# Performance work log

Measured on AMD Instinct MI355X. Metric: run time of the kernel, lower is better.

## Reference

```python
"""Hybrid decoder trunk: DEPTH layers of parallel head-group token mixing plus a squared-ReLU MLP.

Each layer:
  h = RMSNorm(x); one combined input projection h @ w_in is partitioned into
    - MoBA block-sparse attention group (6 heads x 128, rotary, learned top-3 block choice + own causal block)
    - differential attention group (6 heads, q/k split in two 64-dim halves, rotary, learned lambda, per-head RMSNorm)
    - gMLP spatial gating group (4 channel groups x 128, causal 128x128 position mixing inside 128-position chunks)
  group outputs are concatenated (768 + 768 + 512 = D_MODEL) and mapped by one output projection, residual add;
  then RMSNorm -> squared-ReLU MLP (hidden 4*D_MODEL) -> residual add.
A final RMSNorm is applied to the residual stream.
Input x: (BATCH, SEQ, D_MODEL) float32. Output: (BATCH, SEQ, D_MODEL).
"""
import math
import jax, jax.numpy as jnp
from jax import lax

D_MODEL = 2048
BATCH = 1
SEQ = 8192
DEPTH = 4

HEAD_DIM = 128
MOBA_HEADS = 6
DIFF_HEADS = 6
SGU_GROUPS = 4
SGU_GROUP_DIM = HEAD_DIM
MOBA_WIDTH = MOBA_HEADS * HEAD_DIM
DIFF_WIDTH = DIFF_HEADS * HEAD_DIM
SGU_WIDTH = SGU_GROUPS * SGU_GROUP_DIM
DIFF_QK_DIM = HEAD_DIM // 2
MOBA_BLOCK = 256
MOBA_TOPK = 3
MOBA_Q_CHUNK = 64
ATTN_Q_BLOCK = 128
SGU_CHUNK = 128
D_FF = 4 * D_MODEL
ROPE_THETA = 10000.0
EPS = 1e-6
IN_WIDTH = 3 * MOBA_WIDTH + 3 * DIFF_WIDTH + 2 * SGU_WIDTH
IN_SPLITS = [MOBA_WIDTH, 2 * MOBA_WIDTH, 3 * MOBA_WIDTH,
             3 * MOBA_WIDTH + DIFF_WIDTH, 3 * MOBA_WIDTH + 2 * DIFF_WIDTH,
             3 * MOBA_WIDTH + 3 * DIFF_WIDTH, 3 * MOBA_WIDTH + 3 * DIFF_WIDTH + SGU_WIDTH]


def rms_norm(x, g):
    xf = x.astype(jnp.float32)
    y = xf * lax.rsqrt(jnp.mean(xf * xf, axis=-1, keepdims=True) + EPS)
    return (y * g.astype(jnp.float32)).astype(x.dtype)


def rope_tables(seq, dim):
    inv = 1.0 / (ROPE_THETA ** (jnp.arange(0, dim, 2, dtype=jnp.float32) / dim))
    ang = jnp.arange(seq, dtype=jnp.float32)[:, None] * inv[None, :]
    return jnp.cos(ang), jnp.sin(ang)


def apply_rope(x, cos, sin):
    half = x.shape[-1] // 2
    bshape = (1, x.shape[1]) + (1,) * (x.ndim - 3) + (half,)
    c = cos.reshape(bshape)
    s = sin.reshape(bshape)
    xf = x.astype(jnp.float32)
    x1, x2 = xf[..., :half], xf[..., half:]
    return jnp.concatenate([x1 * c - x2 * s, x2 * c + x1 * s], axis=-1).astype(x.dtype)


def moba_attention(q, k, v, cos, sin):
    B, S, H, Dh = q.shape
    q = apply_rope(q, cos, sin)
    k = apply_rope(k, cos, sin)
    n_blk = -(-S // MOBA_BLOCK)
    s_pad = n_blk * MOBA_BLOCK
    pad = ((0, 0), (0, 0), (0, s_pad - S), (0, 0))
    q = jnp.pad(q.transpose(0, 2, 1, 3), pad)
    k = jnp.pad(k.transpose(0, 2, 1, 3), pad)
    v = jnp.pad(v.transpose(0, 2, 1, 3), pad)
    kb = k.reshape(B, H, n_blk, MOBA_BLOCK, Dh)
    vb = v.reshape(B, H, n_blk, MOBA_BLOCK, Dh)
    k_mean = jnp.mean(kb.astype(jnp.float32), axis=3)
    scale = Dh ** -0.5
    k_sel = min(MOBA_TOPK, n_blk)
    n_chunks = s_pad // MOBA_Q_CHUNK
    qc = q.reshape(B, H, n_chunks, MOBA_Q_CHUNK, Dh).transpose(2, 0, 1, 3, 4)
    bi = jnp.arange(B)[:, None, None, None]
    hi = jnp.arange(H)[None, :, None, None]
    blk_ids = jnp.arange(n_blk)

    def chunk_fn(args):
        q_c, c = args
        q_start = c * MOBA_Q_CHUNK
        own = q_start // MOBA_BLOCK
        gate = jnp.einsum('bhqd,bhnd->bhqn', q_c.astype(jnp.float32), k_mean)
        gate = jnp.where(blk_ids[None, None, None, :] < own, gate, -jnp.inf)
        _, sel = lax.top_k(gate, k_sel)
        sel_valid = jnp.arange(k_sel) < own
        k_g = kb[bi, hi, sel]
        v_g = vb[bi, hi, sel]
        s_sel = jnp.einsum('bhqd,bhqkld->bhqkl', q_c, k_g).astype(jnp.float32) * scale
        s_sel = jnp.where(sel_valid[None, None, None, :, None], s_sel, -jnp.inf)
        s_sel = s_sel.reshape(B, H, MOBA_Q_CHUNK, k_sel * MOBA_BLOCK)
        k_own = lax.dynamic_slice_in_dim(kb, own, 1, axis=2)[:, :, 0]
        v_own = lax.dynamic_slice_in_dim(vb, own, 1, axis=2)[:, :, 0]
        s_own = jnp.einsum('bhqd,bhld->bhql', q_c, k_own).astype(jnp.float32) * scale
        q_pos = q_start + jnp.arange(MOBA_Q_CHUNK)
        k_pos = own * MOBA_BLOCK + jnp.arange(MOBA_BLOCK)
        s_own = jnp.where(k_pos[None, :] <= q_pos[:, None], s_own, -jnp.inf)
        p = jax.nn.softmax(jnp.concatenate([s_sel, s_own], axis=-1), axis=-1).astype(v.dtype)
        p_sel = p[..., :k_sel * MOBA_BLOCK].reshape(B, H, MOBA_Q_CHUNK, k_sel, MOBA_BLOCK)
        p_own = p[..., k_sel * MOBA_BLOCK:]
        return (jnp.einsum('bhqkl,bhqkld->bhqd', p_sel, v_g)
                + jnp.einsum('bhql,bhld->bhqd', p_own, v_own))

    out = lax.map(chunk_fn, (qc, jnp.arange(n_chunks)))
    out = out.transpose(1, 2, 0, 3, 4).reshape(B, H, s_pad, Dh)[:, :, :S]
    return out.transpose(0, 2, 1, 3)


def diff_attention(q, k, v, lam_params, subln_g, lambda_init, cos, sin):
    B, S, H, _, dq = q.shape
    q = apply_rope(q, cos, sin)
    k = apply_rope(k, cos, sin)
    lp = lam_params.astype(jnp.float32)
    lam = jnp.exp(jnp.sum(lp[0] * lp[1])) - jnp.exp(jnp.sum(lp[2] * lp[3])) + lambda_init
    scale = dq ** -0.5
    nqb = S // ATTN_Q_BLOCK
    qb = q.reshape(B, nqb, ATTN_Q_BLOCK, H, 2, dq).transpose(1, 0, 2, 3, 4, 5)
    k_pos = jnp.arange(S)

    def block_fn(args):
        q_blk, i = args
        s = jnp.einsum('bqhcd,bkhcd->bhcqk', q_blk, k).astype(jnp.float32) * scale
        q_pos = i * ATTN_Q_BLOCK + jnp.arange(ATTN_Q_BLOCK)
        s = jnp.where(k_pos[None, :] <= q_pos[:, None], s, -jnp.inf)
        p = jax.nn.softmax(s, axis=-1)
        a = p[:, :, 0] - lam * p[:, :, 1]
        return jnp.einsum('bhqk,bkhd->bqhd', a.astype(v.dtype), v)

    o = lax.map(block_fn, (qb, jnp.arange(nqb)))
    o = o.transpose(1, 0, 2, 3, 4).reshape(B, S, H, v.shape[-1])
    return rms_norm(o, subln_g) * (1.0 - lambda_init)


def spatial_gating(u, v, ln_g, ln_b, w_s, b_s):
    B, S, G, C = v.shape
    vf = v.astype(jnp.float32)
    mu = jnp.mean(vf, axis=-1, keepdims=True)
    var = jnp.mean(jnp.square(vf - mu), axis=-1, keepdims=True)
    vn = ((vf - mu) * lax.rsqrt(var + EPS) * ln_g.astype(jnp.float32) + ln_b.astype(jnp.float32)).astype(v.dtype)
    nc = S // SGU_CHUNK
    vn = vn.reshape(B, nc, SGU_CHUNK, G, C)
    tri = jnp.tril(jnp.ones((SGU_CHUNK, SGU_CHUNK), dtype=bool))
    w = jnp.where(tri[None], w_s, jnp.zeros_like(w_s))
    mixed = jnp.einsum('gts,bnsgc->bntgc', w, vn) + b_s.T[None, None, :, :, None]
    return u * mixed.reshape(B, S, G, C)


def setup_inputs(seed: int = 0) -> dict:
    key = jax.random.key(seed)
    ks = jax.random.split(key, 14)
    f32 = jnp.float32

    def nrm(k, shape, scale):
        return jax.random.normal(k, shape, f32) * scale

    return {
        'x': nrm(ks[0], (BATCH, SEQ, D_MODEL), 1.0),
        'attn_norm_g': 1.0 + nrm(ks[1], (DEPTH, D_MODEL), 0.02),
        'w_in': nrm(ks[2], (DEPTH, D_MODEL, IN_WIDTH), D_MODEL ** -0.5),
        'diff_lambda': nrm(ks[3], (DEPTH, 4, DIFF_QK_DIM), 0.1),
        'diff_subln_g': 1.0 + nrm(ks[4], (DEPTH, HEAD_DIM), 0.02),
        'sgu_ln_g': 1.0 + nrm(ks[5], (DEPTH, SGU_GROUPS, SGU_GROUP_DIM), 0.02),
        'sgu_ln_b': nrm(ks[6], (DEPTH, SGU_GROUPS, SGU_GROUP_DIM), 0.02),
        'sgu_w': nrm(ks[7], (DEPTH, SGU_GROUPS, SGU_CHUNK, SGU_CHUNK), SGU_CHUNK ** -0.5),
        'sgu_b': 1.0 + nrm(ks[8], (DEPTH, SGU_GROUPS, SGU_CHUNK), 0.1),
        'w_out': nrm(ks[9], (DEPTH, D_MODEL, D_MODEL), D_MODEL ** -0.5),
        'mlp_norm_g': 1.0 + nrm(ks[10], (DEPTH, D_MODEL), 0.02),
        'w_mlp_in': nrm(ks[11], (DEPTH, D_MODEL, D_FF), D_MODEL ** -0.5),
        'w_mlp_out': nrm(ks[12], (DEPTH, D_FF, D_MODEL), D_FF ** -0.5),
        'final_norm_g': 1.0 + nrm(ks[13], (D_MODEL,), 0.02),
    }


def reference(x, attn_norm_g, w_in, diff_lambda, diff_subln_g, sgu_ln_g, sgu_ln_b,
              sgu_w, sgu_b, w_out, mlp_norm_g, w_mlp_in, w_mlp_out, final_norm_g):
    B, S, _ = x.shape
    cos_m, sin_m = rope_tables(S, HEAD_DIM)
    cos_d, sin_d = rope_tables(S, DIFF_QK_DIM)
    for l in range(DEPTH):
        lambda_init = 0.8 - 0.6 * math.exp(-0.3 * l)
        h = rms_norm(x, attn_norm_g[l])
        proj = h @ w_in[l]
        mq, mk, mv, dq, dk, dv, su, sv = jnp.split(proj, IN_SPLITS, axis=-1)
        moba_o = moba_attention(mq.reshape(B, S, MOBA_HEADS, HEAD_DIM),
                                mk.reshape(B, S, MOBA_HEADS, HEAD_DIM),
                                mv.reshape(B, S, MOBA_HEADS, HEAD_DIM), cos_m, sin_m)
        diff_o = diff_attention(dq.reshape(B, S, DIFF_HEADS, 2, DIFF_QK_DIM),
                                dk.reshape(B, S, DIFF_HEADS, 2, DIFF_QK_DIM),
                                dv.reshape(B, S, DIFF_HEADS, HEAD_DIM),
                                diff_lambda[l], diff_subln_g[l], lambda_init, cos_d, sin_d)
        sgu_o = spatial_gating(jax.nn.gelu(su).reshape(B, S, SGU_GROUPS, SGU_GROUP_DIM),
                               jax.nn.gelu(sv).reshape(B, S, SGU_GROUPS, SGU_GROUP_DIM),
                               sgu_ln_g[l], sgu_ln_b[l], sgu_w[l], sgu_b[l])
        mix = jnp.concatenate([moba_o.reshape(B, S, MOBA_WIDTH),
                               diff_o.reshape(B, S, DIFF_WIDTH),
                               sgu_o.reshape(B, S, SGU_WIDTH)], axis=-1)
        x = x + mix @ w_out[l]
        h = rms_norm(x, mlp_norm_g[l])
        x = x + jnp.square(jax.nn.relu(h @ w_mlp_in[l])) @ w_mlp_out[l]
    return rms_norm(x, final_norm_g)
```

## Files before the change

kernel.hip:

```cpp
#include <hip/hip_runtime.h>
#include <hip/hip_cooperative_groups.h>
#include <cstdio>
#include <cstdint>
namespace cg = cooperative_groups;

namespace pg8 {
#define PG8_LAS __attribute__((address_space(3)))
typedef unsigned short bf16_t;
typedef short bf16x8 __attribute__((ext_vector_type(8)));
typedef float f32x4 __attribute__((ext_vector_type(4)));
typedef unsigned u32x4 __attribute__((ext_vector_type(4)));
typedef unsigned u32x2 __attribute__((ext_vector_type(2)));
constexpr int BM = 256, BK = 64, HALF = 128, HTB = HALF * BK * 2  , STAGE_BYTES = 8 * HTB, NXCD = 8, WGM = 8;

__host__ __device__ __forceinline__ int lds_byte(int r, int c) { const int st = (r >> 4) * 2 + (c >> 5), rr = r & 15, cc = c & 31, ob = rr * 64 + cc * 2; return st * 1024 + (ob ^ (((ob >> 9) & 1) << 5)); }
__host__ __device__ __forceinline__ void stage_rc(int b, int& R, int& C) { const int st = b / 1024, sb = b % 1024, swz = sb ^ (((sb >> 9) & 1) << 5); R = (st >> 1) * 16 + swz / 64; C = (st & 1) * 32 + (swz % 64) / 2; }
__host__ __device__ __forceinline__ int perm32(int rho) { const int n = rho >> 4, i = rho & 15; return 8 * (i >> 2) + 4 * n + (i & 3); }

struct Unit { int pm, pn, ui; };
struct Gemm { const bf16_t* A; const bf16_t* Bt; int M, N, K; };

struct StaticOrder {
    int nM, nN, nwg, G, c;
    __host__ __device__ void init(int M, int N, int G_, int c_) { nM = M / BM; nN = N / BM; nwg = nM * nN; G = G_; c = c_; }
// ... 240 lines not shown
    float* out; unsigned char* ws;
};

__device__ __forceinline__ void transpose_item(const float* W, int K, int N, bf16* WT, LAS float* scr, int item, int lane, const float* gk) {
    const int nblk = N / 32, kb = item / nblk, nb = item % nblk, k0 = 64 * kb, n0 = 32 * nb;
    float wv[32];
#pragma unroll
    for (int i = 0; i < 32; ++i) { const int kk = 2 * i + (lane >> 5); wv[i] = W[(size_t)(k0 + kk) * N + n0 + (lane & 31)]; }
    if (gk) {
#pragma unroll
        for (int i = 0; i < 32; ++i) wv[i] *= gk[k0 + 2 * i + (lane >> 5)];
    }
#pragma unroll
    for (int i = 0; i < 32; ++i) { const int kk = 2 * i + (lane >> 5); scr[kk * 33 + (lane & 31)] = wv[i]; }
    asm volatile("s_waitcnt lgkmcnt(0)" ::: "memory");
    const int c = lane & 7;
#pragma unroll
    for (int j = 0; j < 4; ++j) { const int n = (lane >> 3) + 8 * j; const LAS float* s = scr + (8 * c) * 33 + n;
        u32x4 o; o.x = pk2(s[0 * 33], s[1 * 33]); o.y = pk2(s[2 * 33], s[3 * 33]); o.z = pk2(s[4 * 33], s[5 * 33]); o.w = pk2(s[6 * 33], s[7 * 33]);
        *(u32x4*)(WT + (size_t)(n0 + n) * K + k0 + 8 * c) = o; }
    asm volatile("s_waitcnt lgkmcnt(0)" ::: "memory");
}

constexpr int NU_ATT = 192 + 384, NU_ALL = NU_ATT + 256;
__device__ __forceinline__ float unit_cost(int u) { return u < 192 ? 4.0f * (float)((u & 31) + 1) : (u < NU_ATT ? 1.7f * (float)(((u - 192) & 63) + 1) : 0.5f); }

constexpr int W_I_IN = (DM / 64) * (INW / 32), W_I_OUT = (DM / 64) * (DM / 32), W_I_1 = (DM / 64) * (DFF / 32), W_I_2 = (DFF / 64) * (DM / 32);
constexpr int W_PER_LAYER = W_I_IN + W_I_OUT + W_I_1 + W_I_2;
constexpr int FILL_UNITS = 256;
constexpr int W_REM = W_PER_LAYER - FILL_UNITS * 32;
__device__ __forceinline__ void convert_item(const Params& p, int l, int r, LAS float* scr, int lane) {
    if (r < W_I_IN) { transpose_item(p.w_in + (size_t)l * DM * INW, DM, INW, (bf16*)(p.ws + WS_WIN) + (size_t)l * INW * DM, scr, r, lane, p.attn_g + (size_t)l * DM); return; } r -= W_I_IN;
    if (r < W_I_OUT) { transpose_item(p.w_out + (size_t)l * DM * DM, DM, DM, (bf16*)(p.ws + WS_WOUT) + (size_t)l * DM * DM, scr, r, lane, nullptr); return; } r -= W_I_OUT;
    if (r < W_I_1) { transpose_item(p.w1 + (size_t)l * DM * DFF, DM, DFF, (bf16*)(p.ws + WS_W1) + (size_t)l * DFF * DM, scr, r, lane, p.mlp_g + (size_t)l * DM); return; } r -= W_I_1;
    transpose_item(p.w2 + (size_t)l * DFF * DM, DFF, DM, (bf16*)(p.ws + WS_W2) + (size_t)l * DM * DFF, scr, r, lane, nullptr);
}
__device__ __forceinline__ void fill_convert(const Params& p, int l, LAS unsigned char* lds, unsigned* ctr) {
    const int tid = tid_opaque(), lane = tid & 63, wave = tid >> 6;
    volatile LAS int* misc = (volatile LAS int*)(lds + LDS_MISC);
    LAS float* scr = (LAS float*)(lds + wave * 16384);
    for (;;) {
        if (tid == 0) misc[2] = (int)atomicAdd(ctr, 1u);
        __syncthreads();
        const int u = misc[2];
        __syncthreads();
        if (u >= FILL_UNITS) break;
        for (int k = 0; k < 4; ++k) convert_item(p, l, u * 32 + wave * 4 + k, scr, lane);
    }
}
__device__ __forceinline__ void phase_weights(const Params& p, LAS unsigned char* lds) {
    const int tid = tid_opaque(), lane = tid & 63, wave = tid >> 6;
    LAS float* scr = (LAS float*)(lds + wave * 16384);
    const int gw = blockIdx.x * NWAVES + wave, NGW = gridDim.x * NWAVES;
    for (int it = gw; it < W_PER_LAYER + (DEPTH - 1) * W_REM; it += NGW) {
        if (it < W_PER_LAYER) convert_item(p, 0, it, scr, lane);
        else { const int k = it - W_PER_LAYER; convert_item(p, 1 + k / W_REM, FILL_UNITS * 32 + k % W_REM, scr, lane); }
    }
    if (blockIdx.x == 0) {
        unsigned* ctl = (unsigned*)(p.ws + WS_CTL);
        if (tid < 64) ctl[tid] = 0u;
        int* order = (int*)(p.ws + WS_ORDER);
        for (int u = tid; u < NU_ALL; u += NTHR) {
            const float cu = unit_cost(u); int rank = 0;
            for (int j = 0; j < NU_ALL; ++j) { const float cj = unit_cost(j); rank += (cj > cu || (cj == cu && j < u)) ? 1 : 0; }
            order[rank] = u;
        }
    }
}

__device__ __forceinline__ void phase_x0(const float* X, bf16* XB, float* SS0) {
    const int tid = tid_opaque(), lane = tid & 63, wave = tid >> 6;
    const int gw = blockIdx.x * NWAVES + wave, NGW = gridDim.x * NWAVES;
    for (int m = gw; m < SEQ; m += NGW) {
        const f32x4* xr = (const f32x4*)(X + (size_t)m * DM) + lane;
        f32x4 v[8]; float s = 0.f;
#pragma unroll
        for (int j = 0; j < 8; ++j) { v[j] = xr[64 * j]; s += (v[j].x * v[j].x + v[j].y * v[j].y) + (v[j].z * v[j].z + v[j].w * v[j].w); }
        s = wave_sum(s, lane);
        if (lane < 32) SS0[(size_t)m * 32 + lane] = lane == 0 ? s : 0.f;
        u32x2* o8 = (u32x2*)(XB + (size_t)m * DM) + lane;
#pragma unroll
        for (int j = 0; j < 8; ++j) { u32x2 w; w.x = pk2(v[j].x, v[j].y); w.y = pk2(v[j].z, v[j].w); o8[64 * j] = w; }
    }
}
__device__ __forceinline__ void phase_norm_f32(const bf16* X, const float* g, const float* SS, float* O) {
    const int tid = tid_opaque(), lane = tid & 63, wave = tid >> 6;
    const int gw = blockIdx.x * NWAVES + wave, NGW = gridDim.x * NWAVES;
// ... 147 lines not shown
            const float u = gelu_t(__uint_as_float(((unsigned)ur[i]) << 16));
            const float o = u * (acc[i] + br[i]);
            mix[tok * DM + 1536 + g * 128 + c] = (bf16)(pk2(o, 0.f) & 0xffffu);
        }
    }
}

constexpr int KT_BYTES = 16384, VT_BYTES = 16384;
constexpr int ABUF = KT_BYTES + VT_BYTES;
constexpr float LOG2E = 1.4426950408889634f;

__device__ __forceinline__ void tile_dma(LAS unsigned char* slot, const bf16* proj, const bf16* vt, int kcol, int hh, int kbase, int wave, int lane) {
#pragma unroll
    for (int i = 0; i < 2; ++i) { const int c = i * 8 + wave, row = 4 * c + (lane >> 4), g = (lane & 15) ^ (row & 15);
        __builtin_amdgcn_global_load_lds((const unsigned*)(proj + (size_t)(kbase + row) * INW + kcol + g * 8), (LAS unsigned*)(slot + c * 1024), 16, 0, 0); }
#pragma unroll
    for (int i = 0; i < 2; ++i) { const int c = i * 8 + wave, row = 8 * c + (lane >> 3), g = (lane & 7) ^ ((row >> 1) & 7);
        __builtin_amdgcn_global_load_lds((const unsigned*)(vt + ((size_t)hh * 128 + row) * SEQ + kbase + g * 8), (LAS unsigned*)(slot + KT_BYTES + c * 1024), 16, 0, 0); }
}

#define TOP3_INSERT(v, n) do { if ((v) > v0 || ((v) == v0 && (n) < i0)) { v2 = v1; i2 = i1; v1 = v0; i1 = i0; v0 = (v); i0 = (n); } \
    else if ((v) > v1 || ((v) == v1 && (n) < i1)) { v2 = v1; i2 = i1; v1 = (v); i1 = (n); } \
    else if ((v) > v2 || ((v) == v2 && (n) < i2)) { v2 = (v); i2 = (n); } } while (0)
template <int MODE>
__device__ __forceinline__ void attn_unit(const Params& p, int layer, int h, int qb, LAS unsigned char* lds, float lam, float lam_init) {
    constexpr int NKS = MODE == 0 ? 8 : 4;
    const int tid = tid_opaque(), lane = tid & 63, wave = __builtin_amdgcn_readfirstlane(tid >> 6), r = lane & 31, hf = lane >> 5;
    const int grp = wave >> 2;
    const bf16* proj = (const bf16*)(p.ws + WS_PROJ);
    const bf16* vt = (const bf16*)(p.ws + WS_VT);
    bf16* mix = (bf16*)(p.ws + WS_MIX);
    int wrow0, ntiles, qcol, kcol, kc0, hh; float scale;
    if (MODE == 0) { wrow0 = qb * 256 + 32 * wave; ntiles = 4 * (qb + 1); qcol = C_MQ + h * 128; kcol = C_MK + h * 128; kc0 = 0; hh = h; scale = 0.08838834764831845f * LOG2E; }
    else { wrow0 = qb * 128 + 32 * (wave & 3); ntiles = 2 * (qb + 1); qcol = C_DQ + h * 128 + grp * 64; kcol = C_DK + h * 128; kc0 = grp * 64; hh = 6 + h; scale = 0.125f * LOG2E; }
    const int q = wrow0 + r;
    bf16x8 qf[NKS];
#pragma unroll
    for (int ks = 0; ks < NKS; ++ks) qf[ks] = *(const bf16x8*)(proj + (size_t)q * INW + qcol + 16 * ks + 8 * hf);
    unsigned selmask = 0xffffffffu;
    if (MODE == 0) {
        const int own = qb;
        selmask = 1u << own;
        if (own > 0) {
            f32x16 gt;
#pragma unroll
            for (int i = 0; i < 16; ++i) gt[i] = 0.f;
            const float* kmg = (const float*)(p.ws + WS_KM) + ((size_t)h * 32 + r) * 128 + 8 * hf;
#pragma unroll
            for (int ks = 0; ks < 8; ++ks) {
                const f32x4 a0 = *(const f32x4*)(kmg + 16 * ks), a1 = *(const f32x4*)(kmg + 16 * ks + 4);
                u32x4 hi; hi.x = pk2(a0.x, a0.y); hi.y = pk2(a0.z, a0.w); hi.z = pk2(a1.x, a1.y); hi.w = pk2(a1.z, a1.w);
                u32x4 lo; lo.x = pk2(a0.x - bf_lo(hi.x), a0.y - bf_hi(hi.x)); lo.y = pk2(a0.z - bf_lo(hi.y), a0.w - bf_hi(hi.y));
                lo.z = pk2(a1.x - bf_lo(hi.z), a1.y - bf_hi(hi.z)); lo.w = pk2(a1.z - bf_lo(hi.w), a1.w - bf_hi(hi.w));
                gt = MFMA32(__builtin_bit_cast(bf16x8, hi), qf[ks], gt);
                gt = MFMA32(__builtin_bit_cast(bf16x8, lo), qf[ks], gt);
            }
            float v0 = -INFINITY, v1 = -INFINITY, v2 = -INFINITY; int i0 = 64, i1 = 64, i2 = 64;
#pragma unroll
            for (int i = 0; i < 16; ++i) { const int n = crow(i, hf); if (n < own) TOP3_INSERT(gt[i], n); }
            const float pv0 = shx(v0, 32, lane), pv1 = shx(v1, 32, lane), pv2 = shx(v2, 32, lane);
            const int pi0 = shxi(i0, 32, lane), pi1 = shxi(i1, 32, lane), pi2 = shxi(i2, 32, lane);
            if (pi0 < 64) TOP3_INSERT(pv0, pi0);
            if (pi1 < 64) TOP3_INSERT(pv1, pi1);
            if (pi2 < 64) TOP3_INSERT(pv2, pi2);
            if (i0 < 64) selmask |= 1u << i0;
            if (i1 < 64) selmask |= 1u << i1;
            if (i2 < 64) selmask |= 1u << i2;
        }
    }
    f32x16 o[4];
#pragma unroll
    for (int d = 0; d < 4; ++d)
#pragma unroll
        for (int i = 0; i < 16; ++i) o[d][i] = 0.f;
    float m = -1e30f, l = 0.f;
    bf16x8 pf[4];
#pragma unroll
    for (int k = 0; k < 4; ++k) pf[k] = (bf16x8){0, 0, 0, 0, 0, 0, 0, 0};
    bool prev_on = false;
    tile_dma(lds, proj, vt, kcol, hh, 0, wave, lane);
    const unsigned ck = (unsigned)(r * 256 + 16 * ((r & 15) ^ hf));
    const unsigned cv = (unsigned)(KT_BYTES + r * 128 + 16 * (((r >> 1) & 7) ^ hf));
    asm volatile("s_waitcnt vmcnt(0)" ::: "memory");
    __syncthreads();
#define ATTN_BACK(vbuf) do { _Pragma("unroll") for (int k2 = 0; k2 < 2; ++k2) { bf16x8 vf_[2][4]; \
        _Pragma("unroll") for (int kk = 0; kk < 2; ++kk) { _Pragma("unroll") for (int d = 0; d < 4; ++d) { \
            const unsigned x_ = ((vbuf) + cv) ^ (unsigned)(32 * (2 * k2 + kk)); \
            vf_[kk][d] = *(const LAS bf16x8*)(lds + x_ + 4096 * d); } } \
        __builtin_amdgcn_sched_barrier(0); \
        _Pragma("unroll") for (int kk = 0; kk < 2; ++kk) { _Pragma("unroll") for (int d = 0; d < 4; ++d) o[d] = MFMA32(vf_[kk][d], pf[2 * k2 + kk], o[d]); } } } while (0)
    int slot = 0;
    for (int t = 0; t < ntiles; ++t) {
        const int kbase = t * 64;
        const unsigned buf = (unsigned)(slot * ABUF);
        const unsigned bufp = (unsigned)((slot == 0 ? 2 : slot - 1) * ABUF);
        const int nslot = slot == 2 ? 0 : slot + 1;
        if (t + 1 < ntiles) tile_dma(lds + nslot * ABUF, proj, vt, kcol, hh, kbase + 64, wave, lane);
        if (grp == 1 && prev_on) ATTN_BACK(bufp);
        bool lane_on = true;
        if (MODE == 0) lane_on = (selmask >> (t >> 2)) & 1u;
        const bool wave_on = (kbase <= wrow0 + 31) && (__builtin_amdgcn_ballot_w64(lane_on) != 0ull);
        if (wave_on) {
            f32x16 s[2];
#pragma unroll
            for (int b = 0; b < 2; ++b) {
#pragma unroll
                for (int i = 0; i < 16; ++i) s[b][i] = 0.f;
                bf16x8 kf[NKS];
#pragma unroll
                for (int ks = 0; ks < NKS; ++ks) kf[ks] = *(const LAS bf16x8*)(lds + ((buf + 8192u * b + ck) ^ (unsigned)(2 * kc0 + 32 * ks)));
                __builtin_amdgcn_sched_barrier(0);
#pragma unroll
                for (int ks = 0; ks < NKS; ++ks) s[b] = MFMA32(kf[ks], qf[ks], s[b]);
            }
            const bool diag = (kbase + 63 > wrow0);
            float mx = -INFINITY;
            bool lane_off = false;
            if (diag) {
                asm volatile("" ::: "memory");
#pragma unroll
                for (int b = 0; b < 2; ++b)
#pragma unroll
                    for (int i = 0; i < 16; ++i) {
                        const int key = kbase + 32 * b + crow(i, hf);
                        const bool ok = lane_on && (key <= q);
                        s[b][i] = ok ? s[b][i] : -INFINITY;
                        mx = fmaxf(mx, s[b][i]);
                    }
            } else {
#pragma unroll
                for (int b = 0; b < 2; ++b)
#pragma unroll
                    for (int i = 0; i < 16; ++i) mx = fmaxf(mx, s[b][i]);
                if (MODE == 0) { lane_off = !lane_on; mx = lane_on ? mx : -INFINITY; }
            }
            mx = fmaxf(mx, shx32(mx, lane));
            const float mn = fmaxf(m, mx);
            const float alpha = __builtin_amdgcn_exp2f((m - mn) * scale);
            const float mns = lane_off ? INFINITY : mn * scale;
            float ls = 0.f;
#pragma unroll
            for (int b = 0; b < 2; ++b)
#pragma unroll
                for (int i = 0; i < 16; ++i) { const float pv = __builtin_amdgcn_exp2f(s[b][i] * scale - mns); s[b][i] = pv; ls += pv; }
            l = l * alpha + ls;
            if (__builtin_amdgcn_ballot_w64(mn != m) != 0ull) {
#pragma unroll
                for (int d = 0; d < 4; ++d)
#pragma unroll
                    for (int i = 0; i < 16; ++i) o[d][i] *= alpha;
            }
            m = mn;
#pragma unroll
            for (int b = 0; b < 2; ++b)
#pragma unroll
                for (int ss = 0; ss < 2; ++ss) {
                    u32x4 pu;
                    pu.x = pk2(s[b][8 * ss + 0], s[b][8 * ss + 1]); pu.y = pk2(s[b][8 * ss + 2], s[b][8 * ss + 3]);
                    pu.z = pk2(s[b][8 * ss + 4], s[b][8 * ss + 5]); pu.w = pk2(s[b][8 * ss + 6], s[b][8 * ss + 7]);
                    pf[2 * b + ss] = __builtin_bit_cast(bf16x8, pu);
                }
            if (grp == 0) ATTN_BACK(buf);
        }
        prev_on = wave_on;
        slot = nslot;
        asm volatile("s_waitcnt vmcnt(0)" ::: "memory");
        __syncthreads();
    }
    if (grp == 1 && prev_on) { const unsigned bufp = (unsigned)((slot == 0 ? 2 : slot - 1) * ABUF); ATTN_BACK(bufp); }
#undef ATTN_BACK
    const float lt = l + shx(l, 32, lane);
    const float inv = 1.f / lt;
    if (MODE == 0) {
#pragma unroll
        for (int d = 0; d < 4; ++d)
#pragma unroll
            for (int g4 = 0; g4 < 4; ++g4) {
                u32x2 w; w.x = pk2(o[d][4 * g4] * inv, o[d][4 * g4 + 1] * inv); w.y = pk2(o[d][4 * g4 + 2] * inv, o[d][4 * g4 + 3] * inv);
                *(u32x2*)(mix + (size_t)q * DM + h * 128 + 32 * d + 8 * g4 + 4 * hf) = w;
            }
    } else {
        __syncthreads();
        LAS float* ex = (LAS float*)lds;
        const int wi = wave & 3;
        if (wave >= 4) {
#pragma unroll
            for (int d = 0; d < 4; ++d)
#pragma unroll
                for (int i = 0; i < 16; ++i) ex[(wi * 64 + d * 16 + i) * 64 + lane] = o[d][i] * inv;
        }
        __syncthreads();
        if (wave < 4) {
            int ly = layer; asm volatile("" : "+s"(ly));
            float c08 = 0.8f, c06 = 0.6f; asm volatile("" : "+s"(c08), "+s"(c06));
            const float lin = c08 - c06 * __expf(-0.3f * (float)ly);
            const float* lp = p.diff_lambda + (size_t)ly * 256;
            const float la = wave_sum(lp[lane] * lp[64 + lane], lane), lb = wave_sum(lp[128 + lane] * lp[192 + lane], lane);
            const float lamv = __expf(la) - __expf(lb) + lin, oml = 1.f - lin;
            float ss = 0.f;
#pragma unroll
            for (int d = 0; d < 4; ++d) {
#pragma unroll
                for (int i = 0; i < 16; ++i) { const float v = o[d][i] * inv - lamv * ex[(wi * 64 + d * 16 + i) * 64 + lane]; o[d][i] = v; ss += v * v; }
                __builtin_amdgcn_sched_barrier(0);
            }
            ss += shx(ss, 32, lane);
            const float rs = rsqrtf(ss * (1.f / 128.f) + EPS) * oml;
            const float* sg = p.subln_g + (size_t)layer * 128;
#pragma unroll
            for (int d = 0; d < 4; ++d)
#pragma unroll
                for (int g4 = 0; g4 < 4; ++g4) {
                    const int dv = 32 * d + 8 * g4 + 4 * hf;
                    const f32x4 gg = *(const f32x4*)(sg + dv);
                    u32x2 w; w.x = pk2(o[d][4 * g4] * rs * gg.x, o[d][4 * g4 + 1] * rs * gg.y); w.y = pk2(o[d][4 * g4 + 2] * rs * gg.z, o[d][4 * g4 + 3] * rs * gg.w);
                    *(u32x2*)(mix + (size_t)q * DM + 768 + h * 128 + dv) = w;
                }
        }
        __syncthreads();
    }
}

__device__ __forceinline__ void phase_attn(const Params& p, int layer, LAS unsigned char* lds) {
    const int tid = tid_opaque();
    volatile LAS int* misc = (volatile LAS int*)(lds + LDS_MISC);
    const float lam = 0.f, lam_init = 0.f;
    unsigned* ctr = (unsigned*)(p.ws + WS_CTL) + layer;
    const int* order = (const int*)(p.ws + WS_ORDER);
    for (;;) {
        if (tid == 0) misc[0] = (int)atomicAdd(ctr, 1u);
        __syncthreads();
        const int idx = misc[0];
        __syncthreads();
        if (idx >= NU_ALL) break;
        const int u = order[idx];
        if (u < 192) attn_unit<0>(p, layer, u >> 5, u & 31, lds, lam, lam_init);
        else if (u < NU_ATT) { const int v = u - 192; attn_unit<1>(p, layer, v >> 6, v & 63, lds, lam, lam_init); }
        else sgu_item(p, layer, u - NU_ATT);
    }
}

#define XB_TMO      128
#define XB_XCNT(j)  (256  + 64 * (j))
#define XB_XSUB(j)  (1280 + 64 * (j))
#define XB_XGEN(j)  (2304 + 64 * (j))
#define XB_TOP      3328
#define XB_TOPGEN   3392
#define XCD_BAR_WORDS 3456
#define XB_SPIN_CAP (1u << 18)

__device__ __forceinline__ unsigned xb_ld(unsigned* p)              { return __hip_atomic_load(p, __ATOMIC_RELAXED, __HIP_MEMORY_SCOPE_AGENT); }
__device__ __forceinline__ unsigned xb_add(unsigned* p, unsigned v) { return __hip_atomic_fetch_add(p, v, __ATOMIC_RELAXED, __HIP_MEMORY_SCOPE_AGENT); }
__device__ __forceinline__ unsigned xb_xcc_id() { return (unsigned)__builtin_amdgcn_s_getreg((3 << 11) | 20) & 0xFu; }
#define XB_SPIN(cond, bar) do { unsigned _sp = 0; while (cond) { __builtin_amdgcn_s_sleep(1); \
    if ((++_sp & 255u) == 0u) { if (xb_ld(&(bar)[XB_TMO])) break; if (_sp > XB_SPIN_CAP) { atomicAdd(&(bar)[XB_TMO], 1u); break; } } } } while (0)

struct XcdBarrier {
    unsigned* bar; unsigned x;
    volatile LAS unsigned* st;
};

// ... 48 lines not shown

__global__ void __launch_bounds__(NTHR, 2) trunk_fwd(Params p) {
    extern __shared__ __attribute__((aligned(16))) unsigned char lds_raw[];
    LAS unsigned char* lds = (LAS unsigned char*)lds_raw;
    cg::grid_group grid = cg::this_grid();
    const int G = gridDim.x, bid = blockIdx.x;
    unsigned char* ws = p.ws;
    bf16* H = (bf16*)(ws + WS_H); bf16* PROJ = (bf16*)(ws + WS_PROJ); bf16* MIX = (bf16*)(ws + WS_MIX); bf16* HID = (bf16*)(ws + WS_HID);

    volatile LAS unsigned* xst = (volatile LAS unsigned*)(lds + LDS_MISC + 64);
    if (threadIdx.x < 4) xst[threadIdx.x] = 0u;
    if (bid == 0) { unsigned* bw = (unsigned*)(ws + WS_BAR); for (int i = threadIdx.x; i < XCD_BAR_WORDS; i += NTHR) bw[i] = 0u; }
    phase_weights(p, lds);
    float* SS = (float*)(ws + WS_SS);
    phase_x0(p.x, H, SS);
    grid.sync();
    const XcdBarrier xb = xcd_barrier_post((unsigned*)(ws + WS_BAR), xst);
#define GRID_BAR() xcd_barrier(xb)
    for (int layer = 0; layer < DEPTH; ++layer) {
        {
            pg8::Gemm g{H, (const bf16*)(ws + WS_WIN) + (size_t)layer * INW * DM, SEQ, INW, DM}; pg8::StaticOrder S; S.init(SEQ, INW, G, bid);
            pg8::EpiBf16<0> E{PROJ, INW, SS + (size_t)(2 * layer) * SEQ * 32, 1.f / DM, (const LAS float*)(lds + 131072)};
            pg8::gemm_phase(lds, g, S, E);
            pg8::Unit u3;
            if (layer + 1 < DEPTH && !S.next(2, u3)) fill_convert(p, layer + 1, lds, (unsigned*)(ws + WS_CTL) + 8 + layer);
        }
        GRID_BAR();
        for (int u = bid; u < 32 * 40; u += G) post_unit(p, layer, u, lds);
        GRID_BAR();
        phase_attn(p, layer, lds);
        GRID_BAR();
        {
            pg8::Gemm g{MIX, (const bf16*)(ws + WS_WOUT) + (size_t)layer * DM * DM, SEQ, DM, DM}; pg8::StaticOrder S; S.init(SEQ, DM, G, bid);
            pg8::EpiResid E{H, SS + (size_t)(2 * layer + 1) * SEQ * 32, DM};
            pg8::gemm_phase(lds, g, S, E);
        }
        GRID_BAR();
        {
            pg8::Gemm g{H, (const bf16*)(ws + WS_W1) + (size_t)layer * DFF * DM, SEQ, DFF, DM}; pg8::StaticOrder S; S.init(SEQ, DFF, G, bid);
            pg8::EpiBf16<1> E{HID, DFF, SS + (size_t)(2 * layer + 1) * SEQ * 32, 1.f / DM, (const LAS float*)(lds + 131072)};
            pg8::gemm_phase(lds, g, S, E);
        }
        GRID_BAR();
        {
            pg8::Gemm g{HID, (const bf16*)(ws + WS_W2) + (size_t)layer * DM * DFF, SEQ, DM, DFF}; pg8::StaticOrder S; S.init(SEQ, DM, G, bid);
            pg8::EpiResid E{H, SS + (size_t)(2 * layer + 2) * SEQ * 32, DM};
            pg8::gemm_phase(lds, g, S, E);
        }
        GRID_BAR();
    }
    phase_norm_f32(H, p.final_g, SS + (size_t)8 * SEQ * 32, p.out);
}

// ... 24 lines not shown
```

Measured before the change: 4.891 ms.

## Restructure MoBA attention into gathered per-block units with partial-softmax merge

MoBA attention is split into a separate gate/selection pass that writes per-query block masks, an own-block unit, and gathered units that collect the queries selecting each key block chunk and attend only over that block. Partial (max, sum, output) records are written to a workspace and combined in a new merge phase, which replaces the old per-query loop that walked all causal tiles and skipped unselected ones through masking. Weight conversion for later layers moves from overlapping the first GEMM tail into the upfront weights phase, and the inner MFMA loops get extra scheduling barriers. This adds two grid barriers per layer, extra workspace traffic for the partial records, and an atomic-built gather list in LDS.

```diff
diff --git a/kernel.hip b/kernel.hip
--- a/kernel.hip
+++ b/kernel.hip
@@ -286,47 +286,48 @@
     asm volatile("s_waitcnt lgkmcnt(0)" ::: "memory");
 }
 
-constexpr int NU_ATT = 192 + 384, NU_ALL = NU_ATT + 256;
-__device__ __forceinline__ float unit_cost(int u) { return u < 192 ? 4.0f * (float)((u & 31) + 1) : (u < NU_ATT ? 1.7f * (float)(((u - 192) & 63) + 1) : 0.5f); }
-
-constexpr int W_I_IN = (DM / 64) * (INW / 32), W_I_OUT = (DM / 64) * (DM / 32), W_I_1 = (DM / 64) * (DFF / 32), W_I_2 = (DFF / 64) * (DM / 32);
-constexpr int W_PER_LAYER = W_I_IN + W_I_OUT + W_I_1 + W_I_2;
-constexpr int FILL_UNITS = 256;
-constexpr int W_REM = W_PER_LAYER - FILL_UNITS * 32;
-__device__ __forceinline__ void convert_item(const Params& p, int l, int r, LAS float* scr, int lane) {
-    if (r < W_I_IN) { transpose_item(p.w_in + (size_t)l * DM * INW, DM, INW, (bf16*)(p.ws + WS_WIN) + (size_t)l * INW * DM, scr, r, lane, p.attn_g + (size_t)l * DM); return; } r -= W_I_IN;
-    if (r < W_I_OUT) { transpose_item(p.w_out + (size_t)l * DM * DM, DM, DM, (bf16*)(p.ws + WS_WOUT) + (size_t)l * DM * DM, scr, r, lane, nullptr); return; } r -= W_I_OUT;
-    if (r < W_I_1) { transpose_item(p.w1 + (size_t)l * DM * DFF, DM, DFF, (bf16*)(p.ws + WS_W1) + (size_t)l * DFF * DM, scr, r, lane, p.mlp_g + (size_t)l * DM); return; } r -= W_I_1;
-    transpose_item(p.w2 + (size_t)l * DFF * DM, DFF, DM, (bf16*)(p.ws + WS_W2) + (size_t)l * DM * DFF, scr, r, lane, nullptr);
-}
-__device__ __forceinline__ void fill_convert(const Params& p, int l, LAS unsigned char* lds, unsigned* ctr) {
-    const int tid = tid_opaque(), lane = tid & 63, wave = tid >> 6;
-    volatile LAS int* misc = (volatile LAS int*)(lds + LDS_MISC);
-    LAS float* scr = (LAS float*)(lds + wave * 16384);
-    for (;;) {
-        if (tid == 0) misc[2] = (int)atomicAdd(ctr, 1u);
-        __syncthreads();
-        const int u = misc[2];
-        __syncthreads();
-        if (u >= FILL_UNITS) break;
-        for (int k = 0; k < 4; ++k) convert_item(p, l, u * 32 + wave * 4 + k, scr, lane);
-    }
-}
+constexpr int NU_OWN = 192, NU_GAT = 456, NU_DIF = 384, NU_SGU = 256;
+constexpr int U_GAT = NU_OWN, U_DIF = U_GAT + NU_GAT, U_SGU = U_DIF + NU_DIF, NU_ALL = U_SGU + NU_SGU;
+constexpr size_t WS_PART = WS_XRES;
+__device__ __forceinline__ void gat_decode(int v, int& n, int& C) {
+    if (v < 28) { n = v >> 2; C = v & 3; }
+    else if (v < 52) { const int w = v - 28; n = 7 + w / 3; C = 1 + w % 3; }
+    else if (v < 68) { const int w = v - 52; n = 15 + (w >> 1); C = 2 + (w & 1); }
+    else { n = 23 + (v - 68); C = 3; }
+}
+__device__ __forceinline__ float unit_cost(int u) {
+    if (u < U_GAT) return 3.0f;
+    if (u < U_DIF) { int n, C; gat_decode((u - U_GAT) % 76, n, C); const int bs = (n + 1 > 8 * C) ? n + 1 : 8 * C; float cnt = 0.f;
+        for (int b = bs; b < 8 * C + 8; ++b) cnt += 256.f * (b < 3 ? (float)b : 3.f) / (float)b;
+        return 4.0f * (cnt * (1.f / 256.f) + 0.5f); }
+    if (u < U_SGU) return 1.7f * (float)(((u - U_DIF) & 63) + 1);
+    return 0.5f;
+}
+
 __device__ __forceinline__ void phase_weights(const Params& p, LAS unsigned char* lds) {
     const int tid = tid_opaque(), lane = tid & 63, wave = tid >> 6;
     LAS float* scr = (LAS float*)(lds + wave * 16384);
     const int gw = blockIdx.x * NWAVES + wave, NGW = gridDim.x * NWAVES;
-    for (int it = gw; it < W_PER_LAYER + (DEPTH - 1) * W_REM; it += NGW) {
-        if (it < W_PER_LAYER) convert_item(p, 0, it, scr, lane);
-        else { const int k = it - W_PER_LAYER; convert_item(p, 1 + k / W_REM, FILL_UNITS * 32 + k % W_REM, scr, lane); }
+    constexpr int I_IN = (DM / 64) * (INW / 32), I_OUT = (DM / 64) * (DM / 32), I_1 = (DM / 64) * (DFF / 32), I_2 = (DFF / 64) * (DM / 32);
+    constexpr int PER_LAYER = I_IN + I_OUT + I_1 + I_2;
+    for (int it = gw; it < DEPTH * PER_LAYER; it += NGW) {
+        const int l = it / PER_LAYER; int r = it % PER_LAYER;
+        if (r < I_IN) { transpose_item(p.w_in + (size_t)l * DM * INW, DM, INW, (bf16*)(p.ws + WS_WIN) + (size_t)l * INW * DM, scr, r, lane, p.attn_g + (size_t)l * DM); continue; } r -= I_IN;
+        if (r < I_OUT) { transpose_item(p.w_out + (size_t)l * DM * DM, DM, DM, (bf16*)(p.ws + WS_WOUT) + (size_t)l * DM * DM, scr, r, lane, nullptr); continue; } r -= I_OUT;
+        if (r < I_1) { transpose_item(p.w1 + (size_t)l * DM * DFF, DM, DFF, (bf16*)(p.ws + WS_W1) + (size_t)l * DFF * DM, scr, r, lane, p.mlp_g + (size_t)l * DM); continue; } r -= I_1;
+        transpose_item(p.w2 + (size_t)l * DFF * DM, DFF, DM, (bf16*)(p.ws + WS_W2) + (size_t)l * DM * DFF, scr, r, lane, nullptr);
     }
     if (blockIdx.x == 0) {
         unsigned* ctl = (unsigned*)(p.ws + WS_CTL);
         if (tid < 64) ctl[tid] = 0u;
         int* order = (int*)(p.ws + WS_ORDER);
+        LAS float* cst = (LAS float*)(lds + 65536);
+        __syncthreads();
+        for (int u = tid; u < NU_ALL; u += NTHR) cst[u] = unit_cost(u);
+        __syncthreads();
         for (int u = tid; u < NU_ALL; u += NTHR) {
-            const float cu = unit_cost(u); int rank = 0;
-            for (int j = 0; j < NU_ALL; ++j) { const float cj = unit_cost(j); rank += (cj > cu || (cj == cu && j < u)) ? 1 : 0; }
+            const float cu = cst[u]; int rank = 0;
+            for (int j = 0; j < NU_ALL; ++j) { const float cj = cst[j]; rank += (cj > cu || (cj == cu && j < u)) ? 1 : 0; }
             order[rank] = u;
         }
     }
@@ -520,52 +521,64 @@
 #define TOP3_INSERT(v, n) do { if ((v) > v0 || ((v) == v0 && (n) < i0)) { v2 = v1; i2 = i1; v1 = v0; i1 = i0; v0 = (v); i0 = (n); } \
     else if ((v) > v1 || ((v) == v1 && (n) < i1)) { v2 = v1; i2 = i1; v1 = (v); i1 = (n); } \
     else if ((v) > v2 || ((v) == v2 && (n) < i2)) { v2 = (v); i2 = (n); } } while (0)
+__device__ __forceinline__ unsigned moba_gate(const Params& p, int h, int own, const bf16x8 (&qf)[8], int lane) {
+    const int r = lane & 31, hf = lane >> 5;
+    unsigned selmask = 0u;
+    if (own > 0) {
+        f32x16 gt;
+#pragma unroll
+        for (int i = 0; i < 16; ++i) gt[i] = 0.f;
+        const float* kmg = (const float*)(p.ws + WS_KM) + ((size_t)h * 32 + r) * 128 + 8 * hf;
+#pragma unroll
+        for (int ks = 0; ks < 8; ++ks) {
+            const f32x4 a0 = *(const f32x4*)(kmg + 16 * ks), a1 = *(const f32x4*)(kmg + 16 * ks + 4);
+            u32x4 hi; hi.x = pk2(a0.x, a0.y); hi.y = pk2(a0.z, a0.w); hi.z = pk2(a1.x, a1.y); hi.w = pk2(a1.z, a1.w);
+            u32x4 lo; lo.x = pk2(a0.x - bf_lo(hi.x), a0.y - bf_hi(hi.x)); lo.y = pk2(a0.z - bf_lo(hi.y), a0.w - bf_hi(hi.y));
+            lo.z = pk2(a1.x - bf_lo(hi.z), a1.y - bf_hi(hi.z)); lo.w = pk2(a1.z - bf_lo(hi.w), a1.w - bf_hi(hi.w));
+            gt = MFMA32(__builtin_bit_cast(bf16x8, hi), qf[ks], gt);
+            gt = MFMA32(__builtin_bit_cast(bf16x8, lo), qf[ks], gt);
+        }
+        float v0 = -INFINITY, v1 = -INFINITY, v2 = -INFINITY; int i0 = 64, i1 = 64, i2 = 64;
+#pragma unroll
+        for (int i = 0; i < 16; ++i) { const int n = crow(i, hf); if (n < own) TOP3_INSERT(gt[i], n); }
+        const float pv0 = shx(v0, 32, lane), pv1 = shx(v1, 32, lane), pv2 = shx(v2, 32, lane);
+        const int pi0 = shxi(i0, 32, lane), pi1 = shxi(i1, 32, lane), pi2 = shxi(i2, 32, lane);
+        if (pi0 < 64) TOP3_INSERT(pv0, pi0);
+        if (pi1 < 64) TOP3_INSERT(pv1, pi1);
+        if (pi2 < 64) TOP3_INSERT(pv2, pi2);
+        if (i0 < 64) selmask |= 1u << i0;
+        if (i1 < 64) selmask |= 1u << i1;
+        if (i2 < 64) selmask |= 1u << i2;
+    }
+    return selmask;
+}
+__device__ __forceinline__ void sel_item(const Params& p, int item) {
+    const int tid = tid_opaque(), lane = tid & 63, wave = tid >> 6, r = lane & 31, hf = lane >> 5;
+    const int h = item >> 5, qb = item & 31, q = qb * 256 + 32 * wave + r;
+    const bf16* proj = (const bf16*)(p.ws + WS_PROJ);
+    bf16x8 qf[8];
+#pragma unroll
+    for (int ks = 0; ks < 8; ++ks) qf[ks] = *(const bf16x8*)(proj + (size_t)q * INW + C_MQ + h * 128 + 16 * ks + 8 * hf);
+    const unsigned mask = moba_gate(p, h, qb, qf, lane);
+    if (hf == 0) ((unsigned*)(p.ws + WS_SEL))[(size_t)h * SEQ + q] = mask;
+}
 template <int MODE>
-__device__ __forceinline__ void attn_unit(const Params& p, int layer, int h, int qb, LAS unsigned char* lds, float lam, float lam_init) {
-    constexpr int NKS = MODE == 0 ? 8 : 4;
+__device__ __forceinline__ void attn_unit(const Params& p, int layer, int h, int qb, LAS unsigned char* lds, int gq, bool gactive, int gj, int gtile0) {
+    constexpr int NKS = MODE == 1 ? 4 : 8;
     const int tid = tid_opaque(), lane = tid & 63, wave = __builtin_amdgcn_readfirstlane(tid >> 6), r = lane & 31, hf = lane >> 5;
     const int grp = wave >> 2;
     const bf16* proj = (const bf16*)(p.ws + WS_PROJ);
     const bf16* vt = (const bf16*)(p.ws + WS_VT);
     bf16* mix = (bf16*)(p.ws + WS_MIX);
-    int wrow0, ntiles, qcol, kcol, kc0, hh; float scale;
-    if (MODE == 0) { wrow0 = qb * 256 + 32 * wave; ntiles = 4 * (qb + 1); qcol = C_MQ + h * 128; kcol = C_MK + h * 128; kc0 = 0; hh = h; scale = 0.08838834764831845f * LOG2E; }
-    else { wrow0 = qb * 128 + 32 * (wave & 3); ntiles = 2 * (qb + 1); qcol = C_DQ + h * 128 + grp * 64; kcol = C_DK + h * 128; kc0 = grp * 64; hh = 6 + h; scale = 0.125f * LOG2E; }
-    const int q = wrow0 + r;
+    int wrow0, ntiles, qcol, kcol, kc0, hh, tile0; float scale;
+    if (MODE != 1) { wrow0 = MODE == 0 ? qb * 256 + 32 * wave : (1 << 20); tile0 = MODE == 0 ? 4 * qb : gtile0; ntiles = 4; qcol = C_MQ + h * 128; kcol = C_MK + h * 128; kc0 = 0; hh = h; scale = 0.08838834764831845f * LOG2E; }
+    else { tile0 = 0; wrow0 = qb * 128 + 32 * (wave & 3); ntiles = 2 * (qb + 1); qcol = C_DQ + h * 128 + grp * 64; kcol = C_DK + h * 128; kc0 = grp * 64; hh = 6 + h; scale = 0.125f * LOG2E; }
+    const LAS unsigned short* glist = (const LAS unsigned short*)(lds + 102400);
+    int q;
+    if (MODE == 2) { const int idx = gq + 32 * wave + r; q = glist[idx < gj ? idx : 0]; } else q = wrow0 + r;
     bf16x8 qf[NKS];
 #pragma unroll
     for (int ks = 0; ks < NKS; ++ks) qf[ks] = *(const bf16x8*)(proj + (size_t)q * INW + qcol + 16 * ks + 8 * hf);
-    unsigned selmask = 0xffffffffu;
-    if (MODE == 0) {
-        const int own = qb;
-        selmask = 1u << own;
-        if (own > 0) {
-            f32x16 gt;
-#pragma unroll
-            for (int i = 0; i < 16; ++i) gt[i] = 0.f;
-            const float* kmg = (const float*)(p.ws + WS_KM) + ((size_t)h * 32 + r) * 128 + 8 * hf;
-#pragma unroll
-            for (int ks = 0; ks < 8; ++ks) {
-                const f32x4 a0 = *(const f32x4*)(kmg + 16 * ks), a1 = *(const f32x4*)(kmg + 16 * ks + 4);
-                u32x4 hi; hi.x = pk2(a0.x, a0.y); hi.y = pk2(a0.z, a0.w); hi.z = pk2(a1.x, a1.y); hi.w = pk2(a1.z, a1.w);
-                u32x4 lo; lo.x = pk2(a0.x - bf_lo(hi.x), a0.y - bf_hi(hi.x)); lo.y = pk2(a0.z - bf_lo(hi.y), a0.w - bf_hi(hi.y));
-                lo.z = pk2(a1.x - bf_lo(hi.z), a1.y - bf_hi(hi.z)); lo.w = pk2(a1.z - bf_lo(hi.w), a1.w - bf_hi(hi.w));
-                gt = MFMA32(__builtin_bit_cast(bf16x8, hi), qf[ks], gt);
-                gt = MFMA32(__builtin_bit_cast(bf16x8, lo), qf[ks], gt);
-            }
-            float v0 = -INFINITY, v1 = -INFINITY, v2 = -INFINITY; int i0 = 64, i1 = 64, i2 = 64;
-#pragma unroll
-            for (int i = 0; i < 16; ++i) { const int n = crow(i, hf); if (n < own) TOP3_INSERT(gt[i], n); }
-            const float pv0 = shx(v0, 32, lane), pv1 = shx(v1, 32, lane), pv2 = shx(v2, 32, lane);
-            const int pi0 = shxi(i0, 32, lane), pi1 = shxi(i1, 32, lane), pi2 = shxi(i2, 32, lane);
-            if (pi0 < 64) TOP3_INSERT(pv0, pi0);
-            if (pi1 < 64) TOP3_INSERT(pv1, pi1);
-            if (pi2 < 64) TOP3_INSERT(pv2, pi2);
-            if (i0 < 64) selmask |= 1u << i0;
-            if (i1 < 64) selmask |= 1u << i1;
-            if (i2 < 64) selmask |= 1u << i2;
-        }
-    }
     f32x16 o[4];
 #pragma unroll
     for (int d = 0; d < 4; ++d)
@@ -576,42 +589,47 @@
 #pragma unroll
     for (int k = 0; k < 4; ++k) pf[k] = (bf16x8){0, 0, 0, 0, 0, 0, 0, 0};
     bool prev_on = false;
-    tile_dma(lds, proj, vt, kcol, hh, 0, wave, lane);
+    tile_dma(lds, proj, vt, kcol, hh, tile0 * 64, wave, lane);
     const unsigned ck = (unsigned)(r * 256 + 16 * ((r & 15) ^ hf));
     const unsigned cv = (unsigned)(KT_BYTES + r * 128 + 16 * (((r >> 1) & 7) ^ hf));
     asm volatile("s_waitcnt vmcnt(0)" ::: "memory");
     __syncthreads();
-#define ATTN_BACK(vbuf) do { _Pragma("unroll") for (int k2 = 0; k2 < 2; ++k2) { bf16x8 vf_[2][4]; \
-        _Pragma("unroll") for (int kk = 0; kk < 2; ++kk) { _Pragma("unroll") for (int d = 0; d < 4; ++d) { \
-            const unsigned x_ = ((vbuf) + cv) ^ (unsigned)(32 * (2 * k2 + kk)); \
-            vf_[kk][d] = *(const LAS bf16x8*)(lds + x_ + 4096 * d); } } \
+#define ATTN_BACK(vbuf) do { _Pragma("unroll") for (int k4 = 0; k4 < 4; ++k4) { bf16x8 vf_[4]; \
+        _Pragma("unroll") for (int d = 0; d < 4; ++d) { \
+            const unsigned x_ = ((vbuf) + cv) ^ (unsigned)(32 * k4); \
+            vf_[d] = *(const LAS bf16x8*)(lds + x_ + 4096 * d); } \
         __builtin_amdgcn_sched_barrier(0); \
-        _Pragma("unroll") for (int kk = 0; kk < 2; ++kk) { _Pragma("unroll") for (int d = 0; d < 4; ++d) o[d] = MFMA32(vf_[kk][d], pf[2 * k2 + kk], o[d]); } } } while (0)
+        _Pragma("unroll") for (int d = 0; d < 4; ++d) o[d] = MFMA32(vf_[d], pf[k4], o[d]); \
+        __builtin_amdgcn_sched_barrier(0); } } while (0)
+    const bool defer = (MODE == 1) && (grp == 1);
     int slot = 0;
     for (int t = 0; t < ntiles; ++t) {
-        const int kbase = t * 64;
+        const int kbase = (tile0 + t) * 64;
         const unsigned buf = (unsigned)(slot * ABUF);
         const unsigned bufp = (unsigned)((slot == 0 ? 2 : slot - 1) * ABUF);
         const int nslot = slot == 2 ? 0 : slot + 1;
         if (t + 1 < ntiles) tile_dma(lds + nslot * ABUF, proj, vt, kcol, hh, kbase + 64, wave, lane);
-        if (grp == 1 && prev_on) ATTN_BACK(bufp);
-        bool lane_on = true;
-        if (MODE == 0) lane_on = (selmask >> (t >> 2)) & 1u;
-        const bool wave_on = (kbase <= wrow0 + 31) && (__builtin_amdgcn_ballot_w64(lane_on) != 0ull);
+        if (defer && prev_on) ATTN_BACK(bufp);
+        const bool lane_on = true;
+        const bool wave_on = (MODE == 2) || (kbase <= wrow0 + 31);
         if (wave_on) {
             f32x16 s[2];
 #pragma unroll
             for (int b = 0; b < 2; ++b) {
 #pragma unroll
                 for (int i = 0; i < 16; ++i) s[b][i] = 0.f;
-                bf16x8 kf[NKS];
-#pragma unroll
-                for (int ks = 0; ks < NKS; ++ks) kf[ks] = *(const LAS bf16x8*)(lds + ((buf + 8192u * b + ck) ^ (unsigned)(2 * kc0 + 32 * ks)));
-                __builtin_amdgcn_sched_barrier(0);
-#pragma unroll
-                for (int ks = 0; ks < NKS; ++ks) s[b] = MFMA32(kf[ks], qf[ks], s[b]);
+#pragma unroll
+                for (int k0 = 0; k0 < NKS; k0 += 4) {
+                    bf16x8 kf[4];
+#pragma unroll
+                    for (int ks = 0; ks < 4; ++ks) kf[ks] = *(const LAS bf16x8*)(lds + ((buf + 8192u * b + ck) ^ (unsigned)(2 * kc0 + 32 * (k0 + ks))));
+                    __builtin_amdgcn_sched_barrier(0);
+#pragma unroll
+                    for (int ks = 0; ks < 4; ++ks) s[b] = MFMA32(kf[ks], qf[k0 + ks], s[b]);
+                    __builtin_amdgcn_sched_barrier(0);
+                }
             }
-            const bool diag = (kbase + 63 > wrow0);
+            const bool diag = (MODE != 2) && (kbase + 63 > wrow0);
             float mx = -INFINITY;
             bool lane_off = false;
             if (diag) {
@@ -630,7 +648,6 @@
                 for (int b = 0; b < 2; ++b)
 #pragma unroll
                     for (int i = 0; i < 16; ++i) mx = fmaxf(mx, s[b][i]);
-                if (MODE == 0) { lane_off = !lane_on; mx = lane_on ? mx : -INFINITY; }
             }
             mx = fmaxf(mx, shx32(mx, lane));
             const float mn = fmaxf(m, mx);
@@ -642,6 +659,7 @@
 #pragma unroll
                 for (int i = 0; i < 16; ++i) { const float pv = __builtin_amdgcn_exp2f(s[b][i] * scale - mns); s[b][i] = pv; ls += pv; }
             l = l * alpha + ls;
+            __builtin_amdgcn_sched_barrier(0);
             if (__builtin_amdgcn_ballot_w64(mn != m) != 0ull) {
 #pragma unroll
                 for (int d = 0; d < 4; ++d)
@@ -658,25 +676,33 @@
                     pu.z = pk2(s[b][8 * ss + 4], s[b][8 * ss + 5]); pu.w = pk2(s[b][8 * ss + 6], s[b][8 * ss + 7]);
                     pf[2 * b + ss] = __builtin_bit_cast(bf16x8, pu);
                 }
-            if (grp == 0) ATTN_BACK(buf);
+            if (!defer) ATTN_BACK(buf);
         }
         prev_on = wave_on;
         slot = nslot;
         asm volatile("s_waitcnt vmcnt(0)" ::: "memory");
         __syncthreads();
     }
-    if (grp == 1 && prev_on) { const unsigned bufp = (unsigned)((slot == 0 ? 2 : slot - 1) * ABUF); ATTN_BACK(bufp); }
+    if (defer && prev_on) { const unsigned bufp = (unsigned)((slot == 0 ? 2 : slot - 1) * ABUF); ATTN_BACK(bufp); }
 #undef ATTN_BACK
     const float lt = l + shx(l, 32, lane);
     const float inv = 1.f / lt;
-    if (MODE == 0) {
-#pragma unroll
-        for (int d = 0; d < 4; ++d)
-#pragma unroll
-            for (int g4 = 0; g4 < 4; ++g4) {
-                u32x2 w; w.x = pk2(o[d][4 * g4] * inv, o[d][4 * g4 + 1] * inv); w.y = pk2(o[d][4 * g4 + 2] * inv, o[d][4 * g4 + 3] * inv);
-                *(u32x2*)(mix + (size_t)q * DM + h * 128 + 32 * d + 8 * g4 + 4 * hf) = w;
-            }
+    if (MODE != 1) {
+        int q2 = q, jj = 3; bool act = true;
+        if (MODE == 2) {
+            const int t2 = tid_opaque(), idx = gq + 32 * (t2 >> 6) + (t2 & 31); act = idx < gj; q2 = glist[act ? idx : 0];
+            jj = __builtin_popcount(((const unsigned*)(p.ws + WS_SEL))[(size_t)h * SEQ + q2] & ((1u << (gtile0 >> 2)) - 1u)); }
+        if (act) {
+            unsigned* rec = (unsigned*)(p.ws + WS_PART) + (((size_t)h * SEQ + q2) * 4 + jj) * 68;
+            if (hf == 0) { rec[0] = __float_as_uint(m * scale); rec[1] = __float_as_uint(lt); }
+#pragma unroll
+            for (int d = 0; d < 4; ++d)
+#pragma unroll
+                for (int g4 = 0; g4 < 4; ++g4) {
+                    u32x2 w; w.x = pk2(o[d][4 * g4] * inv, o[d][4 * g4 + 1] * inv); w.y = pk2(o[d][4 * g4 + 2] * inv, o[d][4 * g4 + 3] * inv);
+                    *(u32x2*)(rec + 4 + 16 * d + 4 * g4 + 2 * hf) = w;
+                }
+        }
     } else {
         __syncthreads();
         LAS float* ex = (LAS float*)lds;
@@ -719,10 +745,27 @@
     }
 }
 
+__device__ __forceinline__ void gathered_unit(const Params& p, int layer, int h, int v, LAS unsigned char* lds) {
+    const int tid = tid_opaque(), lane = tid & 63, wave = tid >> 6, r = lane & 31;
+    int n, C; gat_decode(v, n, C);
+    const int bs = (n + 1 > 8 * C) ? n + 1 : 8 * C, q0 = bs * 256, q1 = (8 * C + 8) * 256;
+    LAS unsigned short* list = (LAS unsigned short*)(lds + 102400);
+    LAS int* cnt = (LAS int*)(lds + LDS_MISC + 12);
+    const unsigned* sel = (const unsigned*)(p.ws + WS_SEL) + (size_t)h * SEQ;
+    if (tid == 0) *cnt = 0;
+    __syncthreads();
+    for (int q = q0 + tid; q < q1; q += NTHR)
+        if ((sel[q] >> n) & 1u) { const int s = __hip_atomic_fetch_add(cnt, 1, __ATOMIC_RELAXED, __HIP_MEMORY_SCOPE_WORKGROUP); list[s] = (unsigned short)q; }
+    __syncthreads();
+    const int count = *(volatile LAS int*)cnt;
+    for (int g0 = 0; g0 < count; g0 += 256) {
+        attn_unit<2>(p, layer, h, 0, lds, g0, true, count, 4 * n);
+        __syncthreads();
+    }
+}
 __device__ __forceinline__ void phase_attn(const Params& p, int layer, LAS unsigned char* lds) {
     const int tid = tid_opaque();
     volatile LAS int* misc = (volatile LAS int*)(lds + LDS_MISC);
-    const float lam = 0.f, lam_init = 0.f;
     unsigned* ctr = (unsigned*)(p.ws + WS_CTL) + layer;
     const int* order = (const int*)(p.ws + WS_ORDER);
     for (;;) {
@@ -732,9 +775,29 @@
         __syncthreads();
         if (idx >= NU_ALL) break;
         const int u = order[idx];
-        if (u < 192) attn_unit<0>(p, layer, u >> 5, u & 31, lds, lam, lam_init);
-        else if (u < NU_ATT) { const int v = u - 192; attn_unit<1>(p, layer, v >> 6, v & 63, lds, lam, lam_init); }
-        else sgu_item(p, layer, u - NU_ATT);
+        if (u < U_GAT) attn_unit<0>(p, layer, u >> 5, u & 31, lds, 0, true, 3, 0);
+        else if (u < U_DIF) gathered_unit(p, layer, (u - U_GAT) / 76, (u - U_GAT) % 76, lds);
+        else if (u < U_SGU) { const int w = u - U_DIF; attn_unit<1>(p, layer, w >> 6, w & 63, lds, 0, true, 0, 0); }
+        else sgu_item(p, layer, u - U_SGU);
+    }
+}
+__device__ __forceinline__ void phase_merge(const Params& p) {
+    const int tid = tid_opaque(), lane = tid & 63, wave = tid >> 6;
+    const int gw = blockIdx.x * NWAVES + wave, NGW = gridDim.x * NWAVES;
+    bf16* mix = (bf16*)(p.ws + WS_MIX);
+    for (int it = gw; it < 6 * SEQ; it += NGW) {
+        const int h = it / SEQ, q = it % SEQ, cnt = (q >> 8) < 3 ? (q >> 8) : 3;
+        const unsigned* rec = (const unsigned*)(p.ws + WS_PART) + ((size_t)h * SEQ + q) * 4 * 68;
+        float mj[4], lj[4]; unsigned ow[4];
+#pragma unroll
+        for (int j = 0; j < 4; ++j) { const bool ok = (j == 3) || (j < cnt);
+            mj[j] = ok ? __uint_as_float(rec[j * 68]) : -INFINITY; lj[j] = ok ? __uint_as_float(rec[j * 68 + 1]) : 0.f; ow[j] = ok ? rec[j * 68 + 4 + lane] : 0u; }
+        const float M = fmaxf(fmaxf(mj[0], mj[1]), fmaxf(mj[2], mj[3]));
+        float W = 0.f, a0 = 0.f, a1 = 0.f;
+#pragma unroll
+        for (int j = 0; j < 4; ++j) { const float w = lj[j] * __builtin_amdgcn_exp2f(mj[j] - M); W += w; a0 += w * bf_lo(ow[j]); a1 += w * bf_hi(ow[j]); }
+        const float iw = 1.f / W;
+        ((unsigned*)(mix + (size_t)q * DM + h * 128))[lane] = pk2(a0 * iw, a1 * iw);
     }
 }
 
@@ -829,13 +892,15 @@
             pg8::Gemm g{H, (const bf16*)(ws + WS_WIN) + (size_t)layer * INW * DM, SEQ, INW, DM}; pg8::StaticOrder S; S.init(SEQ, INW, G, bid);
             pg8::EpiBf16<0> E{PROJ, INW, SS + (size_t)(2 * layer) * SEQ * 32, 1.f / DM, (const LAS float*)(lds + 131072)};
             pg8::gemm_phase(lds, g, S, E);
-            pg8::Unit u3;
-            if (layer + 1 < DEPTH && !S.next(2, u3)) fill_convert(p, layer + 1, lds, (unsigned*)(ws + WS_CTL) + 8 + layer);
         }
         GRID_BAR();
         for (int u = bid; u < 32 * 40; u += G) post_unit(p, layer, u, lds);
         GRID_BAR();
+        for (int it = bid; it < 192; it += G) sel_item(p, it);
+        GRID_BAR();
         phase_attn(p, layer, lds);
+        GRID_BAR();
+        phase_merge(p);
         GRID_BAR();
         {
             pg8::Gemm g{MIX, (const bf16*)(ws + WS_WOUT) + (size_t)layer * DM * DM, SEQ, DM, DM}; pg8::StaticOrder S; S.init(SEQ, DM, G, bid);
```

Measured after the change: 4.719 ms. 3.5% less time.
